# Performance work log

Hardware: AMD Instinct MI355X
Metric: run time of the kernel (lower is better)

The kernel has to match this reference:

```python
import jax, jax.numpy as jnp
from jax import lax

D_MODEL = 1024
BATCH = 8
SEQ = 2048
DEPTH = 1
DEC_BATCH = 128
DEC_SEQ = 1

N_MEM = 256
RWKV_HEAD = 64
RWKV_HEADS = D_MODEL // RWKV_HEAD
RWKV_WIDTH = RWKV_HEADS * RWKV_HEAD
DECAY_LORA = 64
AAA_LORA = 64
GATE_LORA = 128
RWKV_PROJ = 3 * RWKV_WIDTH + DECAY_LORA + AAA_LORA + GATE_LORA
GN_EPS = 64e-5
LRU_WIDTH = D_MODEL
LRU_BLOCKS = 16
LRU_BLOCK = LRU_WIDTH // LRU_BLOCKS
CONV_WIDTH = 4
LRU_C = 8.0
N_BRANCH = 2
PROJ_WIDTH = RWKV_PROJ + 2 * LRU_WIDTH + N_BRANCH * D_MODEL
XA_HEADS = 4
XA_HEAD = D_MODEL // XA_HEADS
D_FF = 2816
DN_ALPHA = (2.0 * DEPTH) ** 0.25
DN_BETA = (8.0 * DEPTH) ** -0.25
LN_EPS = 1e-5


F32 = jnp.float32


def _layer_norm(x, g, b):
    xf = x.astype(F32)
    mu = jnp.mean(xf, axis=-1, keepdims=True)
    var = jnp.mean(jnp.square(xf - mu), axis=-1, keepdims=True)
    return ((xf - mu) * lax.rsqrt(var + LN_EPS) * g.astype(F32) + b.astype(F32)).astype(x.dtype)


def _swiglu(h, wi, wo):
    u = h @ wi
    gate, up = u[..., :D_FF], u[..., D_FF:]
    return (jax.nn.silu(gate) * up) @ wo


def _rwkv_scan(S0, r, w, k, v, kk, a):
    def step(S, inp):
        r_t, w_t, k_t, v_t, kk_t, a_t = inp
        sa = jnp.einsum('bhvk,bhk->bhv', S, -kk_t)
        S = S * w_t[:, :, None, :] + sa[..., None] * (kk_t * a_t)[:, :, None, :] + v_t[..., None] * k_t[:, :, None, :]
        y = jnp.einsum('bhvk,bhk->bhv', S, r_t)
        return S, y
    xs = tuple(jnp.moveaxis(t, 1, 0) for t in (r, w, k, v, kk, a))
    S, ys = lax.scan(step, S0, xs)
    return S, jnp.moveaxis(ys, 0, 1)


def _lin_combine(c1, c2):
    a1, b1 = c1
    a2, b2 = c2
    return a1 * a2, a2 * b1 + b2


def _mixer(h, S0, shift0, h0, buf0, P):
    B, T, _ = h.shape
    H, N = RWKV_HEADS, RWKV_HEAD
    proj = h @ P['w_in']
    p_rwkv = proj[..., :RWKV_PROJ]
    p_lru = proj[..., RWKV_PROJ:RWKV_PROJ + LRU_WIDTH]
    p_gelu = proj[..., RWKV_PROJ + LRU_WIDTH:RWKV_PROJ + 2 * LRU_WIDTH]
    p_gate = proj[..., RWKV_PROJ + 2 * LRU_WIDTH:]

    prev = jnp.concatenate([shift0[:, None].astype(p_rwkv.dtype), p_rwkv[:, :-1]], axis=1)
    xs = p_rwkv + (prev - p_rwkv) * P['shift_mu']
    W = RWKV_WIDTH
    r = xs[..., :W]
    k = xs[..., W:2 * W]
    v = xs[..., 2 * W:3 * W]
    xw = xs[..., 3 * W:3 * W + DECAY_LORA]
    xa = xs[..., 3 * W + DECAY_LORA:3 * W + DECAY_LORA + AAA_LORA]
    xg = xs[..., 3 * W + DECAY_LORA + AAA_LORA:]
    wlog = -jax.nn.softplus(-(P['decay_w0'] + jnp.tanh(xw) @ P['decay_w2']).astype(F32)) - 0.5
    decay = jnp.exp(-jnp.exp(wlog))
    a = jax.nn.sigmoid((P['aaa_a0'] + xa @ P['aaa_a2']).astype(F32))
    g = jax.nn.sigmoid(xg) @ P['gate_g2']
    rf, kf, vf = r.astype(F32), k.astype(F32), v.astype(F32)
    kk = (kf * P['k_k'].astype(F32)).reshape(B, T, H, N)
    kk = kk / jnp.maximum(jnp.sqrt(jnp.sum(kk * kk, axis=-1, keepdims=True)), 1e-12)
    kf = kf * (1.0 + (a - 1.0) * P['k_a'].astype(F32))
    hd = lambda t: t.reshape(B, T, H, N)
    rh, kh, vh = hd(rf), hd(kf), hd(vf)
    S_new, y = _rwkv_scan(S0.astype(F32), rh, hd(decay), kh, vh, kk, hd(a))
    ym = jnp.mean(y, axis=-1, keepdims=True)
    yv = jnp.mean(jnp.square(y - ym), axis=-1, keepdims=True)
    yn = ((y - ym) * lax.rsqrt(yv + GN_EPS)).reshape(B, T, W) * P['gn_g'].astype(F32) + P['gn_b'].astype(F32)
    bonus = (jnp.sum(rh * kh * P['r_k'].astype(F32), axis=-1, keepdims=True) * vh).reshape(B, T, W)
    rwkv_out = ((yn + bonus) * g.astype(F32)).astype(h.dtype)

    conv_in = jnp.concatenate([buf0.astype(p_lru.dtype), p_lru], axis=1)
    xc = P['conv_b'] + sum(P['conv_w'][j] * conv_in[:, j:j + T] for j in range(CONV_WIDTH))
    new_buf = conv_in[:, -(CONV_WIDTH - 1):]
    xcb = xc.reshape(B, T, LRU_BLOCKS, LRU_BLOCK)
    gr = jax.nn.sigmoid((jnp.einsum('btnc,ncd->btnd', xcb, P['lru_wr']).reshape(B, T, LRU_WIDTH) + P['lru_br']).astype(F32))
    gi = jax.nn.sigmoid((jnp.einsum('btnc,ncd->btnd', xcb, P['lru_wi']).reshape(B, T, LRU_WIDTH) + P['lru_bi']).astype(F32))
    log_a = -LRU_C * gr * jax.nn.softplus(-P['lru_lambda'].astype(F32))
    a_t = jnp.exp(log_a)
    b_t = jnp.sqrt(-jnp.expm1(2.0 * log_a)) * gi * xc.astype(F32)
    b_t = b_t.at[:, 0].add(a_t[:, 0] * h0.astype(F32))
    _, hs = lax.associative_scan(_lin_combine, (a_t, b_t), axis=1)
    lru_out = (hs * jax.nn.gelu(p_gelu.astype(F32))).astype(h.dtype)

    gates = jax.nn.sigmoid(p_gate).reshape(B, T, N_BRANCH, D_MODEL)
    merged = gates[:, :, 0] * rwkv_out + gates[:, :, 1] * lru_out
    out = merged @ P['w_mix_out']
    return out, S_new.astype(h.dtype), p_rwkv[:, -1], hs[:, -1].astype(h.dtype), new_buf


def _xattn(h, mk, mv, wq, wo):
    B, T, _ = h.shape
    q = (h @ wq).reshape(B, T, XA_HEADS, XA_HEAD)
    s = jnp.einsum('bthd,bmhd->bhtm', q, mk).astype(F32) * (XA_HEAD ** -0.5)
    p = jax.nn.softmax(s, axis=-1).astype(h.dtype)
    o = jnp.einsum('bhtm,bmhd->bthd', p, mv).reshape(B, T, D_MODEL)
    return o @ wo


def _layer(h, mk, mv, S0, shift0, h0, buf0, P):
    h = _layer_norm(DN_ALPHA * h + 0.5 * _swiglu(h, P['ffn1_wi'], P['ffn1_wo']), P['ln_g'][0], P['ln_b'][0])
    mix, S_new, shift_new, h_new, buf_new = _mixer(h, S0, shift0, h0, buf0, P)
    h = _layer_norm(DN_ALPHA * h + mix, P['ln_g'][1], P['ln_b'][1])
    h = _layer_norm(DN_ALPHA * h + _xattn(h, mk, mv, P['xa_wq'], P['xa_wo']), P['ln_g'][2], P['ln_b'][2])
    h = _layer_norm(DN_ALPHA * h + 0.5 * _swiglu(h, P['ffn2_wi'], P['ffn2_wo']), P['ln_g'][3], P['ln_b'][3])
    return h, S_new, shift_new, h_new, buf_new


def setup_inputs(seed: int = 0) -> dict:
    key = jax.random.key(seed)
    ks = iter(jax.random.split(key, 64))
    nrm = lambda shape, scale: jax.random.normal(next(ks), shape, F32) * scale
    uni = lambda shape, lo, hi: jax.random.uniform(next(ks), shape, F32, minval=lo, maxval=hi)
    L, D, W = DEPTH, D_MODEL, RWKV_WIDTH
    inv = lambda n: float(n) ** -0.5
    lam_s = uni((L, LRU_WIDTH), 0.9, 0.999) ** (1.0 / LRU_C)
    return {
        'x_prompt': nrm((BATCH, SEQ, D), 1.0),
        'x_sample': nrm((DEC_BATCH, DEC_SEQ, D), 1.0),
        'mem_prompt': nrm((BATCH, N_MEM, D), 1.0),
        'cache_mem_k': nrm((L, DEC_BATCH, N_MEM, XA_HEADS, XA_HEAD), 1.0),
        'cache_mem_v': nrm((L, DEC_BATCH, N_MEM, XA_HEADS, XA_HEAD), 1.0),
        'state_rwkv': nrm((L, DEC_BATCH, RWKV_HEADS, RWKV_HEAD, RWKV_HEAD), 0.5),
        'state_rwkv_shift': nrm((L, DEC_BATCH, RWKV_PROJ), 1.0),
        'state_lru': nrm((L, DEC_BATCH, LRU_WIDTH), 0.5),
        'state_conv': nrm((L, DEC_BATCH, CONV_WIDTH - 1, LRU_WIDTH), 1.0),
        'ln_g': 1.0 + nrm((L, 4, D), 0.02),
        'ln_b': nrm((L, 4, D), 0.02),
        'ffn1_wi': nrm((L, D, 2 * D_FF), inv(D)),
        'ffn1_wo': nrm((L, D_FF, D), inv(D_FF) * DN_BETA),
        'ffn2_wi': nrm((L, D, 2 * D_FF), inv(D)),
        'ffn2_wo': nrm((L, D_FF, D), inv(D_FF) * DN_BETA),
        'w_in': nrm((L, D, PROJ_WIDTH), inv(D)),
        'shift_mu': uni((L, RWKV_PROJ), 0.0, 1.0),
        'decay_w0': uni((L, W), -6.0, -1.0),
        'decay_w2': nrm((L, DECAY_LORA, W), 0.1 * inv(DECAY_LORA)),
        'aaa_a0': nrm((L, W), 0.1),
        'aaa_a2': nrm((L, AAA_LORA, W), 0.1 * inv(AAA_LORA)),
        'gate_g2': nrm((L, GATE_LORA, W), inv(GATE_LORA)),
        'k_k': 0.85 + nrm((L, W), 0.02),
        'k_a': 1.0 + nrm((L, W), 0.02),
        'r_k': nrm((L, RWKV_HEADS, RWKV_HEAD), 0.1),
        'gn_g': 1.0 + nrm((L, W), 0.02),
        'gn_b': nrm((L, W), 0.02),
        'conv_w': nrm((L, CONV_WIDTH, LRU_WIDTH), inv(CONV_WIDTH)),
        'conv_b': nrm((L, LRU_WIDTH), 0.02),
        'lru_wr': nrm((L, LRU_BLOCKS, LRU_BLOCK, LRU_BLOCK), inv(LRU_BLOCK)),
        'lru_br': nrm((L, LRU_WIDTH), 0.02),
        'lru_wi': nrm((L, LRU_BLOCKS, LRU_BLOCK, LRU_BLOCK), inv(LRU_BLOCK)),
        'lru_bi': nrm((L, LRU_WIDTH), 0.02),
        'lru_lambda': jnp.log(lam_s) - jnp.log1p(-lam_s),
        'w_mix_out': nrm((L, D, D), inv(D) * DN_BETA),
        'xa_wq': nrm((L, D, D), inv(D)),
        'xa_wk': nrm((L, D, D), inv(D)),
        'xa_wv': nrm((L, D, D), inv(D)),
        'xa_wo': nrm((L, D, D), inv(D) * DN_BETA),
    }


def reference(x_prompt, x_sample, mem_prompt, cache_mem_k, cache_mem_v, state_rwkv, state_rwkv_shift,
              state_lru, state_conv, ln_g, ln_b, ffn1_wi, ffn1_wo, ffn2_wi, ffn2_wo, w_in, shift_mu,
              decay_w0, decay_w2, aaa_a0, aaa_a2, gate_g2, k_k, k_a, r_k, gn_g, gn_b, conv_w, conv_b,
              lru_wr, lru_br, lru_wi, lru_bi, lru_lambda, w_mix_out, xa_wq, xa_wk, xa_wv, xa_wo):
    dt = x_prompt.dtype
    hp, hs = x_prompt, x_sample
    p_mk, p_mv, p_S, p_sh, p_h, p_cv = [], [], [], [], [], []
    s_S, s_sh, s_h, s_cv = [], [], [], []
    for l in range(DEPTH):
        P = dict(ln_g=ln_g[l], ln_b=ln_b[l], ffn1_wi=ffn1_wi[l], ffn1_wo=ffn1_wo[l], ffn2_wi=ffn2_wi[l],
                 ffn2_wo=ffn2_wo[l], w_in=w_in[l], shift_mu=shift_mu[l], decay_w0=decay_w0[l],
                 decay_w2=decay_w2[l], aaa_a0=aaa_a0[l], aaa_a2=aaa_a2[l], gate_g2=gate_g2[l], k_k=k_k[l],
                 k_a=k_a[l], r_k=r_k[l], gn_g=gn_g[l], gn_b=gn_b[l], conv_w=conv_w[l], conv_b=conv_b[l],
                 lru_wr=lru_wr[l], lru_br=lru_br[l], lru_wi=lru_wi[l], lru_bi=lru_bi[l],
                 lru_lambda=lru_lambda[l], w_mix_out=w_mix_out[l], xa_wq=xa_wq[l], xa_wo=xa_wo[l])
        mk = (mem_prompt @ xa_wk[l]).reshape(BATCH, N_MEM, XA_HEADS, XA_HEAD)
        mv = (mem_prompt @ xa_wv[l]).reshape(BATCH, N_MEM, XA_HEADS, XA_HEAD)
        hp, S1, sh1, h1, b1 = _layer(
            hp, mk, mv,
            jnp.zeros((BATCH, RWKV_HEADS, RWKV_HEAD, RWKV_HEAD), F32),
            jnp.zeros((BATCH, RWKV_PROJ), dt),
            jnp.zeros((BATCH, LRU_WIDTH), F32),
            jnp.zeros((BATCH, CONV_WIDTH - 1, LRU_WIDTH), dt), P)
        p_mk.append(mk); p_mv.append(mv); p_S.append(S1); p_sh.append(sh1); p_h.append(h1); p_cv.append(b1)
# ... rest of the reference not shown
```

## Files before the change

kernel.hip:

```cpp
#include <hip/hip_runtime.h>
#include <hip/hip_cooperative_groups.h>
#include <cstdio>
#include <cstdint>
namespace cg = cooperative_groups;

#define LAS __attribute__((address_space(3)))
typedef unsigned short bf16_t;
typedef short bf16x8 __attribute__((ext_vector_type(8)));
typedef float f32x4 __attribute__((ext_vector_type(4)));
typedef float f32x2 __attribute__((ext_vector_type(2)));
typedef unsigned u32x4 __attribute__((ext_vector_type(4)));
typedef unsigned u32x2 __attribute__((ext_vector_type(2)));

constexpr int D = 1024, T = 2048, NB = 8, MP = NB * T, NS = 128, MT = MP + NS, FF = 2816, RP = 3328, PW = 7424;
constexpr int NWAVES = 8, NTHR = 512;
constexpr float DN_ALPHA = 1.189207115002721f;
constexpr float LN_EPS = 1e-5f, GN_EPS = 64e-5f;

constexpr size_t MiB = 1u << 20;
constexpr size_t WS_WI = 1 * MiB, WS_WO = 12 * MiB, WS_WIN = 19 * MiB, WS_WMIX = 34 * MiB, WS_WQ = 36 * MiB, WS_WOX = 38 * MiB, WS_WKV = 40 * MiB,
                 WS_LORAT = 44 * MiB, WS_LRUT = 46 * MiB, WS_MEMB = 47 * MiB, WS_KB = 51 * MiB, WS_VT = 55 * MiB, WS_HB = 60 * MiB, WS_PRE = 93 * MiB,
                 WS_PR = 158 * MiB, WS_PL = 263 * MiB, WS_GG = 296 * MiB, WS_SG0 = 329 * MiB, WS_GI = 362 * MiB, WS_WD = 395 * MiB, WS_AA = 428 * MiB,
                 WS_G = 461 * MiB, WS_L = 494 * MiB, WS_END = 503 * MiB;
static_assert(WS_G - WS_AA == WS_AA - WS_WD, "WD/AA/G spacing");
// ... 432 lines not shown
#pragma unroll
        for (unsigned j = 0; j < 16; ++j) { const unsigned c = xb_ld(&bar[XB_XCNT(j)]); sum += c; cnt += (c > 0u) ? 1u : 0u; mine = (j == x) ? c : mine; }
        if (sum == G) break;
        __builtin_amdgcn_s_sleep(1);
        if ((++sp & 255u) == 0u) { if (xb_ld(&bar[XB_TMO])) break; if (sp > XB_SPIN_CAP) { atomicAdd(&bar[XB_TMO], 1u); break; } }
    }
    nloc = mine > 0u ? mine : 1u; nx = cnt > 0u ? cnt : 1u;
}
__device__ __forceinline__ void xcd_barrier(unsigned* bar, volatile LAS unsigned* st) {
    asm volatile("s_waitcnt vmcnt(0) lgkmcnt(0)" ::: "memory");
    __syncthreads();
    if (threadIdx.x == 0) {
        __builtin_amdgcn_s_waitcnt(0);
        const unsigned x = xb_xcc_id();
        unsigned nloc = st[0], nx = st[1];
        if (nloc == 0u) { xcd_barrier_complete(bar, x, nloc, nx); st[0] = nloc; st[1] = nx; }
        const unsigned old = xb_add(&bar[XB_XSUB(x)], 1u);
        const unsigned gen = old / nloc;
        if (old + 1u == (gen + 1u) * nloc) {
            __builtin_amdgcn_fence(__ATOMIC_RELEASE, "agent");
            asm volatile("s_waitcnt vmcnt(0)" ::: "memory");
            const unsigned og = xb_add(&bar[XB_TOP], 1u);
            const unsigned tg = og / nx;
            if (og + 1u == (tg + 1u) * nx) xb_add(&bar[XB_TOPGEN], 1u);
            else XB_SPIN(xb_ld(&bar[XB_TOPGEN]) == tg, bar);
            __builtin_amdgcn_fence(__ATOMIC_ACQUIRE, "agent");
            xb_add(&bar[XB_XGEN(x)], 1u);
            asm volatile("s_waitcnt vmcnt(0)" ::: "memory");
        } else {
            XB_SPIN(xb_ld(&bar[XB_XGEN(x)]) == gen, bar);
            __builtin_amdgcn_fence(__ATOMIC_ACQUIRE, "agent");
            asm volatile("s_waitcnt vmcnt(0)" ::: "memory");
        }
    }
    __syncthreads();
}

#define PH_IDS const int tid = opaque(threadIdx.x), lane = tid & 63, wave = __builtin_amdgcn_readfirstlane(tid >> 6), gw = bx * NWAVES + wave, gt = bx * NTHR + tid; (void)lane; (void)gw; (void)gt; PH_PTRS
#define PH_PTRS \
    unsigned char* ws = args.ws; float* out = args.out; \
    bf16_t *WI = (bf16_t*)(ws + WS_WI), *WO = (bf16_t*)(ws + WS_WO), *WIN = (bf16_t*)(ws + WS_WIN), *WMIX = (bf16_t*)(ws + WS_WMIX), *WQ = (bf16_t*)(ws + WS_WQ), *WOX = (bf16_t*)(ws + WS_WOX), \
           *WKV = (bf16_t*)(ws + WS_WKV), *LORAT = (bf16_t*)(ws + WS_LORAT), *LRUT = (bf16_t*)(ws + WS_LRUT), *MEMB = (bf16_t*)(ws + WS_MEMB), *KB = (bf16_t*)(ws + WS_KB), *VT = (bf16_t*)(ws + WS_VT), \
           *HB = (bf16_t*)(ws + WS_HB), *PR = (bf16_t*)(ws + WS_PR), *PL = (bf16_t*)(ws + WS_PL), *GG = (bf16_t*)(ws + WS_GG), *SG0 = (bf16_t*)(ws + WS_SG0), *GI = (bf16_t*)(ws + WS_GI), \
           *WD = (bf16_t*)(ws + WS_WD), *AA = (bf16_t*)(ws + WS_AA), *GB = (bf16_t*)(ws + WS_G), *LB = (bf16_t*)(ws + WS_L); \
    bf16_t *ACT = PR, *XC = HB, *MB = HB, *GR = PL, *LO = GI, *QB = PL, *PB = GG, *OB = SG0; \
    float *PRE = (float*)(ws + WS_PRE), *Y = PRE, *H = out; \
    (void)WI; (void)WO; (void)WIN; (void)WMIX; (void)WQ; (void)WOX; (void)WKV; (void)LORAT; (void)LRUT; (void)MEMB; (void)KB; (void)VT; (void)HB; (void)PR; (void)PL; (void)GG; (void)SG0; (void)GI; \
    (void)WD; (void)AA; (void)GB; (void)LB; (void)ACT; (void)XC; (void)MB; (void)GR; (void)LO; (void)QB; (void)PB; (void)OB; (void)PRE; (void)Y; (void)H;
#define INP(k) (args.in[k])
#ifndef PHSEL
#define PHSEL(k) true
#endif
template <int ph>
__device__ __forceinline__ void run_phase(const Args& args, LAS unsigned char* lds, const int G, const int bx, const bool fin = true) {
    const int ngw = G * NWAVES, ngt = G * NTHR; (void)ngw; (void)ngt;
    switch (ph) {
    case 0: if (PHSEL(0)) { PH_IDS
        const float *x_prompt = INP(0), *x_sample = INP(1), *mem_prompt = INP(2), *decay_w2 = INP(18), *aaa_a2 = INP(20), *gate_g2 = INP(21), *lru_wr = INP(29), *lru_wi = INP(31);
        LAS float* scr = (LAS float*)(lds + wave * 16384);
        constexpr int I_WI = 16 * (2 * FF / 32), I_WO = (FF / 64) * 32, I_WIN = 16 * (PW / 32), I_SQ = 16 * 32;
        constexpr int NIT = I_WI + I_WO + I_WIN + 5 * I_SQ;
        for (int it = gw; it < NIT; it += ngw) {
            int r = it;
            if (r < I_WI) { transpose_item(INP(11), D, 2 * FF, WI, 1, scr, r, lane); continue; } r -= I_WI;
            if (r < I_WO) { transpose_item(INP(12), FF, D, WO, 0, scr, r, lane); continue; } r -= I_WO;
            if (r < I_WIN) { transpose_item(INP(15), D, PW, WIN, 2, scr, r, lane); continue; } r -= I_WIN;
            if (r < I_SQ) { transpose_item(INP(34), D, D, WMIX, 0, scr, r, lane); continue; } r -= I_SQ;
            if (r < I_SQ) { transpose_item(INP(35), D, D, WQ, 0, scr, r, lane); continue; } r -= I_SQ;
            if (r < I_SQ) { transpose_item(INP(36), D, D, WKV, 0, scr, r, lane); continue; } r -= I_SQ;
            if (r < I_SQ) { transpose_item(INP(37), D, D, WKV + (size_t)D * D, 0, scr, r, lane); continue; } r -= I_SQ;
            transpose_item(INP(38), D, D, WOX, 0, scr, r, lane);
        }
        for (int i = gt; i < 3072 * 256; i += ngt) { const int n = i >> 8, k = i & 255; float v = 0.f;
            if (n < 1024) { if (k < 64) v = decay_w2[k * 1024 + n]; } else if (n < 2048) { if (k >= 64 && k < 128) v = aaa_a2[(k - 64) * 1024 + (n - 1024)]; } else { if (k >= 128) v = gate_g2[(k - 128) * 1024 + (n - 2048)]; }
            LORAT[i] = f2bf(v); }
        for (int i = gt; i < 2048 * 256; i += ngt) { const int n = i >> 8, k = i & 255; const int q = n >> 8, bj = (n >> 7) & 1, j = n & 127;
            const int c = 128 * q + j, nb = c >> 6, d = c & 63; const int cin = 256 * (q >> 1) + k; float v = 0.f;
            if ((cin >> 6) == nb) v = (bj ? lru_wi : lru_wr)[(nb * 64 + (cin & 63)) * 64 + d];
            LRUT[i] = f2bf(v); }
        for (int i = gt; i < MT * D / 4; i += ngt) { const f32x4 v = (i < MP * D / 4) ? ((const f32x4*)x_prompt)[i] : ((const f32x4*)x_sample)[i - MP * D / 4];
            ((f32x4*)H)[i] = v; ((u32x2*)HB)[i] = pack4(v); }
        for (int i = gt; i < NB * 256 * D / 4; i += ngt) ((u32x2*)MEMB)[i] = pack4(((const f32x4*)mem_prompt)[i]);
    } break;

    case 1: case 16: if (PHSEL(1)) { PH_IDS
        { pg8::Gemm g{HB, WI, D, D, D}; pg8::Sched S; S.init(MP / 256, 2 * FF / 256, G, bx, 0, D, D); pg8::EpiSwiglu E{ACT}; pg8::gemm_phase(lds, g, S, E); }
        skinny<true>(HB, D, WI, D, D, 0, 2 * FF / 256, 0, bx, G, tid, [&](int row, int tile, int cin, f32x4 a, f32x4 b) {
            f32x4 o = (f32x4){silu(a[0]) * b[0], silu(a[1]) * b[1], silu(a[2]) * b[2], silu(a[3]) * b[3]};
            *(u32x2*)(ACT + (size_t)row * FF + tile * 128 + cin) = pack4(o); });
        if (ph == 1) {
        { pg8::Gemm g{MEMB, WKV, D, D, D}; pg8::Sched S; S.init(8, 8, G, bx, 0, D, D); pg8::EpiKV E{out + O_PMK, out + O_PMV, KB}; pg8::gemm_phase(lds, g, S, E); }
        { pg8::Gemm g{WKV + (size_t)D * D, MEMB, D, D, D}; pg8::Sched S; S.init(4, 8, G, bx, 0, D, D); pg8::EpiBf16 E{VT, NB * 256, 1.0f}; pg8::gemm_phase(lds, g, S, E); }
        }
    } break;
    case 2: case 17: if (PHSEL(2)) { PH_IDS
        { pg8::Gemm g{ACT, WO, FF, FF, FF}; pg8::Sched S; S.init(MP / 256, D / 256, G, bx, 0, FF, FF); pg8::EpiResid E{H, PRE, 0.5f}; pg8::gemm_phase(lds, g, S, E); }
        skinny<false>(ACT, FF, WO, FF, FF, 0, D / 256, 0, bx, G, tid, [&](int row, int tile, int cin, f32x4 a, f32x4) {
            const size_t off = (size_t)row * D + tile * 256 + cin; *(f32x4*)(PRE + off) = *(const f32x4*)(H + off) * DN_ALPHA + a * 0.5f; });
    } break;
    case 3: case 10: case 15: case 18: if (PHSEL(3)) { PH_IDS
        const float *ln_g = INP(9), *ln_b = INP(10);
        const int li = ph == 3 ? 0 : (ph == 10 ? 1 : (ph == 15 ? 2 : 3));
        ln_pass(PRE, ln_g + li * D, ln_b + li * D, H, ph == 18 ? (bf16_t*)nullptr : HB, gw, ngw, lane);
    } break;
    case 4: if (PHSEL(4)) { PH_IDS
        { pg8::Gemm g{HB, WIN, D, D, D}; pg8::Sched S; S.init(MP / 256, PW / 256, G, bx, 0, D, D); pg8::EpiProj E{PR, PL, GG, SG0}; pg8::gemm_phase(lds, g, S, E); }
        skinny<false>(HB, D, WIN, D, D, 0, 17, 0, bx, G, tid, [&](int row, int tile, int cin, f32x4 a, f32x4) {
            if (tile < 13) *(u32x2*)(PR + (size_t)row * RP + tile * 256 + cin) = pack4(a); else *(u32x2*)(PL + (size_t)row * D + (tile - 13) * 256 + cin) = pack4(a); });
        skinny<false>(HB, D, WIN, D, D, 25, 29, 0, bx, G, tid, [&](int row, int tile, int cin, f32x4 a, f32x4) {
            *(u32x2*)(SG0 + (size_t)row * D + (tile - 25) * 256 + cin) = pack4((f32x4){sigm(a[0]), sigm(a[1]), sigm(a[2]), sigm(a[3])}); });
        skinny<true>(HB, D, WIN, D, D, 17, 25, 0, bx, G, tid, [&](int row, int tile, int cin, f32x4 a, f32x4 b) {
            *(u32x2*)(GG + (size_t)row * D + (tile - 17) * 128 + cin) = pack4((f32x4){gelu_t(a[0]) * sigm(b[0]), gelu_t(a[1]) * sigm(b[1]), gelu_t(a[2]) * sigm(b[2]), gelu_t(a[3]) * sigm(b[3])}); });
    } break;
    case 5: if (PHSEL(5)) { PH_IDS
        const float *state_shift = INP(6), *state_conv = INP(8), *shift_mu = INP(16), *conv_w = INP(27), *conv_b = INP(28);
        for (int row = gw; row < MT; row += ngw) {
            const bool smp = row >= MP; const int t = row & (T - 1), b = row >> 11, si = row - MP;
            { const int c = 3072 + 4 * lane; const f32x4 p = unpack4(*(const u32x2*)(PR + (size_t)row * RP + c));
              f32x4 pv = (f32x4){0.f, 0.f, 0.f, 0.f};
              if (smp) pv = *(const f32x4*)(state_shift + (size_t)si * RP + c); else if (t > 0) pv = unpack4(*(const u32x2*)(PR + (size_t)(row - 1) * RP + c));
              const f32x4 mu = *(const f32x4*)(shift_mu + c); f32x4 xs = p + (pv - p) * mu;
              if (lane < 16) xs = (f32x4){tanh_(xs[0]), tanh_(xs[1]), tanh_(xs[2]), tanh_(xs[3])}; else if (lane >= 32) xs = (f32x4){sigm(xs[0]), sigm(xs[1]), sigm(xs[2]), sigm(xs[3])};
              *(u32x2*)(LB + (size_t)row * 256 + 4 * lane) = pack4(xs); }
#pragma unroll
            for (int j = 0; j < 4; ++j) { const int c = 256 * j + 4 * lane;
                const f32x4 p3 = unpack4(*(const u32x2*)(PL + (size_t)row * D + c));
                f32x4 p0 = (f32x4){0.f, 0.f, 0.f, 0.f}, p1 = p0, p2 = p0;
                if (smp) { p0 = *(const f32x4*)(state_conv + ((size_t)si * 3 + 0) * D + c); p1 = *(const f32x4*)(state_conv + ((size_t)si * 3 + 1) * D + c); p2 = *(const f32x4*)(state_conv + ((size_t)si * 3 + 2) * D + c); }
                else { if (t >= 3) p0 = unpack4(*(const u32x2*)(PL + (size_t)(row - 3) * D + c)); if (t >= 2) p1 = unpack4(*(const u32x2*)(PL + (size_t)(row - 2) * D + c)); if (t >= 1) p2 = unpack4(*(const u32x2*)(PL + (size_t)(row - 1) * D + c)); }
                const f32x4 xc = *(const f32x4*)(conv_b + c) + *(const f32x4*)(conv_w + c) * p0 + *(const f32x4*)(conv_w + D + c) * p1 + *(const f32x4*)(conv_w + 2 * D + c) * p2 + *(const f32x4*)(conv_w + 3 * D + c) * p3;
                *(u32x2*)(XC + (size_t)row * D + c) = pack4(xc);
                if (smp) { *(f32x4*)(out + O_SCONV + ((size_t)si * 3 + 0) * D + c) = p1; *(f32x4*)(out + O_SCONV + ((size_t)si * 3 + 1) * D + c) = p2; *(f32x4*)(out + O_SCONV + ((size_t)si * 3 + 2) * D + c) = p3; }
                else if (t >= T - 3) *(f32x4*)(out + O_PCONV + ((size_t)b * 3 + (t - (T - 3))) * D + c) = p3; }
            if (smp || t == T - 1) { float* dst = smp ? out + O_SSHIFT + (size_t)si * RP : out + O_PSHIFT + (size_t)b * RP;
                for (int c = 4 * lane; c < RP; c += 256) *(f32x4*)(dst + c) = unpack4(*(const u32x2*)(PR + (size_t)row * RP + c)); }
        }
    } break;
    case 6: if (PHSEL(6)) { PH_IDS
        const float *decay_w0 = INP(17), *aaa_a0 = INP(19), *lru_br = INP(30), *lru_bi = INP(32);
        { pg8::Gemm g{LB, LORAT, 256, 256, 256}; pg8::Sched S; S.init(MP / 256, 12, G, bx, 0, 256, 256); pg8::EpiLora E{WD, AA, GB, decay_w0, aaa_a0}; pg8::gemm_phase(lds, g, S, E); }
        { pg8::Gemm g{XC, LRUT, D, 256, 256}; pg8::Sched S; S.init(MP / 256, 8, G, bx, 1, D, 256); pg8::EpiLru E{GR, GI, lru_br, lru_bi}; pg8::gemm_phase(lds, g, S, E); }
        skinny<false>(LB, 256, LORAT, 256, 256, 0, 12, 0, bx, G, tid, [&](int row, int tile, int cin, f32x4 a, f32x4) {
            const int kind = tile >> 2, c = (tile & 3) * 256 + cin; f32x4 o = a;
            if (kind == 0) { const f32x4 bb = *(const f32x4*)(decay_w0 + c); o = (f32x4){decay_e(a[0] + bb[0]), decay_e(a[1] + bb[1]), decay_e(a[2] + bb[2]), decay_e(a[3] + bb[3])}; }
            else if (kind == 1) { const f32x4 bb = *(const f32x4*)(aaa_a0 + c); o = (f32x4){sigm(a[0] + bb[0]), sigm(a[1] + bb[1]), sigm(a[2] + bb[2]), sigm(a[3] + bb[3])}; }
            bf16_t* base = WD + (size_t)kind * ((WS_AA - WS_WD) / 2); *(u32x2*)(base + (size_t)row * D + c) = pack4(o); });
        skinny<true>(XC, D, LRUT, 256, 256, 0, 8, 1, bx, G, tid, [&](int row, int tile, int cin, f32x4 a, f32x4 b) {
            const int c = tile * 128 + cin; const f32x4 b0 = *(const f32x4*)(lru_br + c), b1 = *(const f32x4*)(lru_bi + c);
            *(u32x2*)(GR + (size_t)row * D + c) = pack4((f32x4){sigm(a[0] + b0[0]), sigm(a[1] + b0[1]), sigm(a[2] + b0[2]), sigm(a[3] + b0[3])});
            *(u32x2*)(GI + (size_t)row * D + c) = pack4((f32x4){sigm(b[0] + b1[0]), sigm(b[1] + b1[1]), sigm(b[2] + b1[2]), sigm(b[3] + b1[3])}); });
    } break;
    case 7: if (PHSEL(7)) { PH_IDS
        const float *state_rwkv = INP(5), *state_shift = INP(6), *state_lru = INP(7), *shift_mu = INP(16), *k_k = INP(22), *k_a = INP(23), *lru_lambda = INP(33);
        constexpr int TC = 32;
        LAS float* VEC = (LAS float*)lds;
        LAS float* SC = (LAS float*)(lds + 6 * TC * 64 * 4);
        LAS float* YB = (LAS float*)(lds + 6 * TC * 64 * 4 + 1024);
        for (int unit = bx; unit < 256; unit += G) {
            const int b = unit >> 5, h = (unit >> 1) & 15, half = unit & 1;
            const int tt = tid >> 4, cgq = tid & 15, chb = h * 64 + 4 * cgq;
            const f32x4 mu_r = *(const f32x4*)(shift_mu + chb), mu_k = *(const f32x4*)(shift_mu + 1024 + chb), mu_v = *(const f32x4*)(shift_mu + 2048 + chb),
                        kkc = *(const f32x4*)(k_k + chb), kac = *(const f32x4*)(k_a + chb);
            const int rowl = 4 * wave + (lane >> 4), kq = lane & 15, srow = 32 * half + rowl;
            f32x4 S = (f32x4){0.f, 0.f, 0.f, 0.f};
            u32x2 q_r, q_k, q_v, q_rp, q_kp, q_vp, q_e, q_a;
            auto issue = [&](int chunk) {
                const int tg = chunk * TC + tt; const size_t row = (size_t)b * T + tg; const bf16_t* base = PR + row * RP + chb;
                q_r = *(const u32x2*)(base); q_k = *(const u32x2*)(base + 1024); q_v = *(const u32x2*)(base + 2048);
                if (tg > 0) { q_rp = *(const u32x2*)(base - RP); q_kp = *(const u32x2*)(base - RP + 1024); q_vp = *(const u32x2*)(base - RP + 2048); }
                else { q_rp = (u32x2){0u, 0u}; q_kp = q_rp; q_vp = q_rp; }
                q_e = *(const u32x2*)(WD + row * D + chb); q_a = *(const u32x2*)(AA + row * D + chb);
            };
            issue(0);
            for (int chunk = 0; chunk < T / TC; ++chunk) {
                {
                    const f32x4 pr = unpack4(q_r), pk = unpack4(q_k), pv = unpack4(q_v);
                    const f32x4 r = pr + (unpack4(q_rp) - pr) * mu_r, k = pk + (unpack4(q_kp) - pk) * mu_k, v = pv + (unpack4(q_vp) - pv) * mu_v;
                    const f32x4 e = unpack4(q_e), a = unpack4(q_a);
                    const f32x4 w = (f32x4){__expf(-e[0]), __expf(-e[1]), __expf(-e[2]), __expf(-e[3])};
                    f32x4 kk = k * kkc; const float n2 = red16(dot4(kk, kk)); kk = kk * (1.0f / fmaxf(sqrtf(n2), 1e-12f));
                    const f32x4 kp = k * (1.0f + (a - 1.0f) * kac), bv = kk * a, wrv = w * r;
                    const float br = red16(dot4(bv, r)), kr = red16(dot4(kp, r));
                    const int o = tt * 64 + 4 * cgq;
                    *(LAS f32x4*)(VEC + 0 * TC * 64 + o) = -kk; *(LAS f32x4*)(VEC + 1 * TC * 64 + o) = wrv; *(LAS f32x4*)(VEC + 2 * TC * 64 + o) = w;
                    *(LAS f32x4*)(VEC + 3 * TC * 64 + o) = bv; *(LAS f32x4*)(VEC + 4 * TC * 64 + o) = kp; *(LAS f32x4*)(VEC + 5 * TC * 64 + o) = v;
                    if (cgq == 0) *(LAS f32x2*)(SC + 2 * tt) = (f32x2){br, kr};
                }
                __syncthreads();
                if (chunk + 1 < T / TC) issue(chunk + 1);
#pragma unroll 4
                for (int t = 0; t < TC; ++t) {
                    const int o = t * 64 + 4 * kq;
                    const f32x4 nk = *(const LAS f32x4*)(VEC + 0 * TC * 64 + o), wrv = *(const LAS f32x4*)(VEC + 1 * TC * 64 + o), wv = *(const LAS f32x4*)(VEC + 2 * TC * 64 + o),
                                bv = *(const LAS f32x4*)(VEC + 3 * TC * 64 + o), kv = *(const LAS f32x4*)(VEC + 4 * TC * 64 + o);
                    const float vv = VEC[5 * TC * 64 + t * 64 + srow]; const f32x2 sc = *(const LAS f32x2*)(SC + 2 * t);
                    const float sa = red16(dot4(S, nk)), z = red16(dot4(S, wrv));
                    const float y = z + sa * sc.x + vv * sc.y;
                    S = S * wv + bv * sa + kv * vv;
                    if (kq == 0) YB[t * 32 + rowl] = y;
                }
                __syncthreads();
                { const int t2 = tid >> 4, r2 = (tid & 15) * 2;
                  *(f32x2*)(Y + ((size_t)b * T + chunk * TC + t2) * D + h * 64 + 32 * half + r2) = *(const LAS f32x2*)(YB + t2 * 32 + r2); }
            }
            *(f32x4*)(out + O_PRWKV + (((size_t)b * 16 + h) * 64 + srow) * 64 + 4 * kq) = S;
            __syncthreads();
        }
        if (fin) {
            LAS float* V1 = (LAS float*)(lds + wave * 2048);
            const int cgq = lane & 15;
            for (int un = gw; un < NS * 16; un += ngw) {
                const int i = un >> 4, h = un & 15, chb = h * 64 + 4 * cgq; const size_t row = (size_t)MP + i;
                const bf16_t* base = PR + row * RP + chb; const float* sb = state_shift + (size_t)i * RP + chb;
                const f32x4 pr = unpack4(*(const u32x2*)(base)), pk = unpack4(*(const u32x2*)(base + 1024)), pv = unpack4(*(const u32x2*)(base + 2048));
                const f32x4 r = pr + (*(const f32x4*)(sb) - pr) * *(const f32x4*)(shift_mu + chb), k = pk + (*(const f32x4*)(sb + 1024) - pk) * *(const f32x4*)(shift_mu + 1024 + chb),
                            v = pv + (*(const f32x4*)(sb + 2048) - pv) * *(const f32x4*)(shift_mu + 2048 + chb);
                const f32x4 e = unpack4(*(const u32x2*)(WD + row * D + chb)), a = unpack4(*(const u32x2*)(AA + row * D + chb));
                const f32x4 w = (f32x4){__expf(-e[0]), __expf(-e[1]), __expf(-e[2]), __expf(-e[3])};
                f32x4 kk = k * *(const f32x4*)(k_k + chb); const float n2 = red16(dot4(kk, kk)); kk = kk * (1.0f / fmaxf(sqrtf(n2), 1e-12f));
                const f32x4 kp = k * (1.0f + (a - 1.0f) * *(const f32x4*)(k_a + chb)), bv = kk * a, wrv = w * r;
                const float br = red16(dot4(bv, r)), kr = red16(dot4(kp, r));
                if (lane < 16) *(LAS f32x4*)(V1 + 320 + 4 * cgq) = v;
                asm volatile("s_waitcnt lgkmcnt(0)" ::: "memory");
                const f32x4 nk = -kk;
                const size_t sbase = ((size_t)i * 16 + h) * 4096;
#pragma unroll 4
                for (int rg = 0; rg < 16; ++rg) {
                    const int srow = 4 * rg + (lane >> 4);
                    f32x4 S = *(const f32x4*)(state_rwkv + sbase + srow * 64 + 4 * cgq);
                    const float vv = V1[320 + srow];
                    const float sa = red16(dot4(S, nk)), z = red16(dot4(S, wrv));
                    const float y = z + sa * br + vv * kr;
                    S = S * w + bv * sa + kp * vv;
                    *(f32x4*)(out + O_SRWKV + sbase + srow * 64 + 4 * cgq) = S;
                    if (cgq == 0) Y[row * D + h * 64 + srow] = y;
                }
                asm volatile("s_waitcnt lgkmcnt(0)" ::: "memory");
            }
        }
        __syncthreads();
        if (fin) {
            LAS f32x2* sA = (LAS f32x2*)lds; LAS f32x2* sB = (LAS f32x2*)(lds + 4096);
            for (int unit = bx; unit < 128; unit += G) {
                const int b = unit >> 4, l32 = tid & 31, ch = (unit & 15) * 64 + 2 * l32, seg = tid >> 5, t0 = seg * 128;
                const f32x2 lam = *(const f32x2*)(lru_lambda + ch); const float sp0 = softplus_(-lam.x), sp1 = softplus_(-lam.y);
                const size_t base = ((size_t)b * T + t0) * D + ch;
                float A0 = 1.f, B0 = 0.f, A1 = 1.f, B1 = 0.f;
#pragma unroll 8
                for (int t = 0; t < 128; ++t) { const size_t o = base + (size_t)t * D;
                    const unsigned gr = *(const unsigned*)(GR + o), gi = *(const unsigned*)(GI + o), xc = *(const unsigned*)(XC + o);
                    const float la0 = -8.0f * __uint_as_float(gr << 16) * sp0, la1 = -8.0f * __uint_as_float(gr & 0xffff0000u) * sp1;
                    const float a0 = __expf(la0), a1 = __expf(la1);
                    const float b0 = sqrtf(fmaxf(1.0f - a0 * a0, 0.f)) * __uint_as_float(gi << 16) * __uint_as_float(xc << 16);
                    const float b1 = sqrtf(fmaxf(1.0f - a1 * a1, 0.f)) * __uint_as_float(gi & 0xffff0000u) * __uint_as_float(xc & 0xffff0000u);
                    A0 *= a0; B0 = a0 * B0 + b0; A1 *= a1; B1 = a1 * B1 + b1; }
                sA[seg * 32 + l32] = (f32x2){A0, A1}; sB[seg * 32 + l32] = (f32x2){B0, B1};
                __syncthreads();
                float h0 = 0.f, h1 = 0.f;
                for (int s2 = 0; s2 < seg; ++s2) { const f32x2 a = sA[s2 * 32 + l32], bb = sB[s2 * 32 + l32]; h0 = a.x * h0 + bb.x; h1 = a.y * h1 + bb.y; }
#pragma unroll 8
                for (int t = 0; t < 128; ++t) { const size_t o = base + (size_t)t * D;
                    const unsigned gr = *(const unsigned*)(GR + o), gi = *(const unsigned*)(GI + o), xc = *(const unsigned*)(XC + o), gg = *(const unsigned*)(GG + o);
                    const float la0 = -8.0f * __uint_as_float(gr << 16) * sp0, la1 = -8.0f * __uint_as_float(gr & 0xffff0000u) * sp1;
                    const float a0 = __expf(la0), a1 = __expf(la1);
                    const float b0 = sqrtf(fmaxf(1.0f - a0 * a0, 0.f)) * __uint_as_float(gi << 16) * __uint_as_float(xc << 16);
                    const float b1 = sqrtf(fmaxf(1.0f - a1 * a1, 0.f)) * __uint_as_float(gi & 0xffff0000u) * __uint_as_float(xc & 0xffff0000u);
                    h0 = a0 * h0 + b0; h1 = a1 * h1 + b1;
                    *(unsigned*)(LO + o) = cvt_pk_bf16(h0 * __uint_as_float(gg << 16), h1 * __uint_as_float(gg & 0xffff0000u)); }
                if (seg == 15) *(f32x2*)(out + O_PLRU + (size_t)b * D + ch) = (f32x2){h0, h1};
                __syncthreads();
            }
            for (int i = gt; i < NS * D; i += ngt) { const int ch = i & (D - 1); const size_t o = (size_t)MP * D + i;
                const float sp = softplus_(-lru_lambda[ch]);
                const float gr = bf2f(GR[o]), gi = bf2f(GI[o]), xc = bf2f(XC[o]), gg = bf2f(GG[o]);
                const float la = -8.0f * gr * sp, a = __expf(la), bb = sqrtf(fmaxf(-expm1f(2.0f * la), 0.f)) * gi * xc;
                const float hst = a * state_lru[i] + bb; out[O_SLRU + i] = hst; LO[o] = f2bf(hst * gg); }
        }
    } break;
    case 8: if (PHSEL(8)) { PH_IDS
        const float *state_shift = INP(6), *shift_mu = INP(16), *k_a = INP(23), *r_k = INP(24), *gn_g = INP(25), *gn_b = INP(26);
        for (int row = gw; row < MT; row += ngw) {
            const bool smp = row >= MP; const int t = row & (T - 1), si = row - MP;
#pragma unroll
            for (int j = 0; j < 4; ++j) { const int c = 256 * j + 4 * lane;
                const bf16_t* base = PR + (size_t)row * RP + c;
                const f32x4 pr = unpack4(*(const u32x2*)(base)), pk = unpack4(*(const u32x2*)(base + 1024)), pv = unpack4(*(const u32x2*)(base + 2048));
                f32x4 qr = (f32x4){0.f, 0.f, 0.f, 0.f}, qk = qr, qv = qr;
                if (smp) { const float* sb = state_shift + (size_t)si * RP + c; qr = *(const f32x4*)(sb); qk = *(const f32x4*)(sb + 1024); qv = *(const f32x4*)(sb + 2048); }
                else if (t > 0) { qr = unpack4(*(const u32x2*)(base - RP)); qk = unpack4(*(const u32x2*)(base - RP + 1024)); qv = unpack4(*(const u32x2*)(base - RP + 2048)); }
                const f32x4 r = pr + (qr - pr) * *(const f32x4*)(shift_mu + c), k = pk + (qk - pk) * *(const f32x4*)(shift_mu + 1024 + c), v = pv + (qv - pv) * *(const f32x4*)(shift_mu + 2048 + c);
                const f32x4 a = unpack4(*(const u32x2*)(AA + (size_t)row * D + c));
                const f32x4 kp = k * (1.0f + (a - 1.0f) * *(const f32x4*)(k_a + c));
                const float bon = red16(dot4(r * kp, *(const f32x4*)(r_k + c)));
                const f32x4 y = *(const f32x4*)(Y + (size_t)row * D + c);
                const float mean = red16((y.x + y.y) + (y.z + y.w)) * (1.0f / 64.0f);
                const f32x4 dy = y - mean; const float var = red16(dot4(dy, dy)) * (1.0f / 64.0f);
                const f32x4 yn = dy * (1.0f / sqrtf(var + GN_EPS)) * *(const f32x4*)(gn_g + c) + *(const f32x4*)(gn_b + c);
                const f32x4 gg = unpack4(*(const u32x2*)(GB + (size_t)row * D + c)), s0 = unpack4(*(const u32x2*)(SG0 + (size_t)row * D + c)), lo_ = unpack4(*(const u32x2*)(LO + (size_t)row * D + c));
                const f32x4 mg = s0 * ((yn + v * bon) * gg) + lo_;
                *(u32x2*)(MB + (size_t)row * D + c) = pack4(mg); }
        }
        __syncthreads();
        { LAS float* scr = (LAS float*)(lds + wave * 16384);
          constexpr int I_WI = 16 * (2 * FF / 32), I_WO = (FF / 64) * 32;
          for (int it = gw; it < I_WI + I_WO; it += ngw) { if (it < I_WI) transpose_item(INP(13), D, 2 * FF, WI, 1, scr, it, lane); else transpose_item(INP(14), FF, D, WO, 0, scr, it - I_WI, lane); } }
    } break;
    case 9: case 14: if (PHSEL(9)) { PH_IDS
        const bf16_t* Am = ph == 9 ? MB : OB; const bf16_t* Wt = ph == 9 ? WMIX : WOX;
        { pg8::Gemm g{Am, Wt, D, D, D}; pg8::Sched S; S.init(MP / 256, D / 256, G, bx, 0, D, D); pg8::EpiResid E{H, PRE, 1.0f}; pg8::gemm_phase(lds, g, S, E); }
        skinny<false>(Am, D, Wt, D, D, 0, D / 256, 0, bx, G, tid, [&](int row, int tile, int cin, f32x4 a, f32x4) {
            const size_t off = (size_t)row * D + tile * 256 + cin; *(f32x4*)(PRE + off) = *(const f32x4*)(H + off) * DN_ALPHA + a; });
    } break;
    case 11: if (PHSEL(11)) { PH_IDS
        const float qs = 0.0625f * 1.4426950408889634f;
        { pg8::Gemm g{HB, WQ, D, D, D}; pg8::Sched S; S.init(MP / 256, D / 256, G, bx, 0, D, D); pg8::EpiBf16 E{QB, D, qs}; pg8::gemm_phase(lds, g, S, E); }
        skinny<false>(HB, D, WQ, D, D, 0, D / 256, 0, bx, G, tid, [&](int row, int tile, int cin, f32x4 a, f32x4) { *(u32x2*)(QB + (size_t)row * D + tile * 256 + cin) = pack4(a * qs); });
    } break;
    case 12: if (PHSEL(12)) { PH_IDS
        const float *cache_k = INP(3), *cache_v = INP(4);
        { pg8::Gemm g{QB, KB, D, D, 256}; pg8::Sched S; S.init(MP / 256, 4, G, bx, 2, D, D); pg8::EpiSoftmax E{PB}; pg8::gemm_phase(lds, g, S, E); }
        __syncthreads();
        LAS float* sS = (LAS float*)lds;
        LAS float* sO = (LAS float*)(lds + 4096);
        for (int un = bx; un < NS * 4; un += G) {
            const int i = un >> 2, h = un & 3;
            const f32x4 q = unpack4(*(const u32x2*)(QB + (size_t)(MP + i) * D + h * 256 + 4 * lane));
            const float* kb = cache_k + ((size_t)i * 256 * 4 + h) * 256 + 4 * lane;
            const float* vb = cache_v + ((size_t)i * 256 * 4 + h) * 256 + 4 * lane;
#pragma unroll 8
            for (int mm = 0; mm < 32; ++mm) { const int m = wave * 32 + mm; const f32x4 kx = *(const f32x4*)(kb + (size_t)m * 1024);
                const float s = wave_sum(dot4(q, kx)); if (lane == 0) sS[m] = s; }
            __syncthreads();
            float mx = -3.0e38f;
#pragma unroll
            for (int j = 0; j < 4; ++j) mx = fmaxf(mx, sS[lane + 64 * j]);
            mx = wave_max(mx);
            float sum = 0.f;
#pragma unroll
            for (int j = 0; j < 4; ++j) sum += __builtin_amdgcn_exp2f(sS[lane + 64 * j] - mx);
            sum = wave_sum(sum); const float inv = 1.0f / sum;
            f32x4 o = (f32x4){0.f, 0.f, 0.f, 0.f};
#pragma unroll 8
            for (int mm = 0; mm < 32; ++mm) { const int m = wave * 32 + mm; const f32x4 vx = *(const f32x4*)(vb + (size_t)m * 1024);
                const float p = __builtin_amdgcn_exp2f(sS[m] - mx) * inv; o = o + vx * p; }
            *(LAS f32x4*)(sO + wave * 256 + 4 * lane) = o;
            __syncthreads();
            if (tid < 256) { float acc = 0.f;
#pragma unroll
                for (int w8 = 0; w8 < 8; ++w8) acc += sO[w8 * 256 + tid];
                OB[(size_t)(MP + i) * D + h * 256 + tid] = f2bf(acc); }
            __syncthreads();
        }
    } break;
    case 13: if (PHSEL(13)) { PH_IDS pg8::Gemm g{PB, VT, D, NB * 256, 256}; pg8::Sched S; S.init(MP / 256, 4, G, bx, 3, D, NB * 256); pg8::EpiBf16 E{OB, D, 1.0f}; pg8::gemm_phase(lds, g, S, E); } break;
    default: break;
    }
}

// ... 49 lines not shown
```

Measured before the change: 2.549 ms.

## Warp-specialize RWKV-7 prompt scan into producer/consumer waves with double-buffered LDS

Splits the block's 8 waves into 4 producer waves, which load projections, derive the per-token vectors and write Y, and 4 consumer waves, which run the sequential state recurrence. LDS is double-buffered so the scan over one chunk overlaps with derivation of the next, removing one barrier per chunk. Each consumer lane now holds 8 state columns as packed f32x2 with 8-lane DPP reductions and explicitly software-pipelined LDS loads. Only half the waves now do the serial scan, each with more per-lane work, so the gain depends on the latency hidden outweighing that.

```diff
diff --git a/kernel.hip b/kernel.hip
--- a/kernel.hip
+++ b/kernel.hip
@@ -608,58 +608,102 @@
     } break;
     case 7: if (PHSEL(7)) { PH_IDS
         const float *state_rwkv = INP(5), *state_shift = INP(6), *state_lru = INP(7), *shift_mu = INP(16), *k_k = INP(22), *k_a = INP(23), *lru_lambda = INP(33);
-        constexpr int TC = 32;
-        LAS float* VEC = (LAS float*)lds;
-        LAS float* SC = (LAS float*)(lds + 6 * TC * 64 * 4);
-        LAS float* YB = (LAS float*)(lds + 6 * TC * 64 * 4 + 1024);
+        constexpr int TC = 32, VB = 6 * TC * 64;
+        LAS float* VECb = (LAS float*)lds;
+        LAS float* SCb = (LAS float*)(lds + 2 * VB * 4);
+        LAS float* YBb = (LAS float*)(lds + 2 * VB * 4 + 512);
         for (int unit = bx; unit < 256; unit += G) {
             const int b = unit >> 5, h = (unit >> 1) & 15, half = unit & 1;
-            const int tt = tid >> 4, cgq = tid & 15, chb = h * 64 + 4 * cgq;
-            const f32x4 mu_r = *(const f32x4*)(shift_mu + chb), mu_k = *(const f32x4*)(shift_mu + 1024 + chb), mu_v = *(const f32x4*)(shift_mu + 2048 + chb),
-                        kkc = *(const f32x4*)(k_k + chb), kac = *(const f32x4*)(k_a + chb);
-            const int rowl = 4 * wave + (lane >> 4), kq = lane & 15, srow = 32 * half + rowl;
-            f32x4 S = (f32x4){0.f, 0.f, 0.f, 0.f};
-            u32x2 q_r, q_k, q_v, q_rp, q_kp, q_vp, q_e, q_a;
+            const bool producer = wave >= 4;
+            const int ptid = tid & 255, tt0 = ptid >> 4, cgq = ptid & 15, chb = h * 64 + 4 * cgq;
+            f32x4 mu_r, mu_k, mu_v, kkc, kac;
+            u32x2 q_r[2], q_k[2], q_v[2], q_rp[2], q_kp[2], q_vp[2], q_e[2], q_a[2];
             auto issue = [&](int chunk) {
-                const int tg = chunk * TC + tt; const size_t row = (size_t)b * T + tg; const bf16_t* base = PR + row * RP + chb;
-                q_r = *(const u32x2*)(base); q_k = *(const u32x2*)(base + 1024); q_v = *(const u32x2*)(base + 2048);
-                if (tg > 0) { q_rp = *(const u32x2*)(base - RP); q_kp = *(const u32x2*)(base - RP + 1024); q_vp = *(const u32x2*)(base - RP + 2048); }
-                else { q_rp = (u32x2){0u, 0u}; q_kp = q_rp; q_vp = q_rp; }
-                q_e = *(const u32x2*)(WD + row * D + chb); q_a = *(const u32x2*)(AA + row * D + chb);
+#pragma unroll
+                for (int it = 0; it < 2; ++it) {
+                    const int tg = chunk * TC + tt0 + 16 * it; const size_t row = (size_t)b * T + tg; const bf16_t* base = PR + row * RP + chb;
+                    q_r[it] = *(const u32x2*)(base); q_k[it] = *(const u32x2*)(base + 1024); q_v[it] = *(const u32x2*)(base + 2048);
+                    if (tg > 0) { q_rp[it] = *(const u32x2*)(base - RP); q_kp[it] = *(const u32x2*)(base - RP + 1024); q_vp[it] = *(const u32x2*)(base - RP + 2048); }
+                    else { q_rp[it] = (u32x2){0u, 0u}; q_kp[it] = q_rp[it]; q_vp[it] = q_rp[it]; }
+                    q_e[it] = *(const u32x2*)(WD + row * D + chb); q_a[it] = *(const u32x2*)(AA + row * D + chb);
+                }
             };
-            issue(0);
-            for (int chunk = 0; chunk < T / TC; ++chunk) {
-                {
-                    const f32x4 pr = unpack4(q_r), pk = unpack4(q_k), pv = unpack4(q_v);
-                    const f32x4 r = pr + (unpack4(q_rp) - pr) * mu_r, k = pk + (unpack4(q_kp) - pk) * mu_k, v = pv + (unpack4(q_vp) - pv) * mu_v;
-                    const f32x4 e = unpack4(q_e), a = unpack4(q_a);
+            auto derive = [&](int buf) {
+                LAS float* V = VECb + buf * VB;
+#pragma unroll
+                for (int it = 0; it < 2; ++it) {
+                    const int tt = tt0 + 16 * it;
+                    const f32x4 pr = unpack4(q_r[it]), pk = unpack4(q_k[it]), pv = unpack4(q_v[it]);
+                    const f32x4 r = pr + (unpack4(q_rp[it]) - pr) * mu_r, k = pk + (unpack4(q_kp[it]) - pk) * mu_k, v = pv + (unpack4(q_vp[it]) - pv) * mu_v;
+                    const f32x4 e = unpack4(q_e[it]), a = unpack4(q_a[it]);
                     const f32x4 w = (f32x4){__expf(-e[0]), __expf(-e[1]), __expf(-e[2]), __expf(-e[3])};
                     f32x4 kk = k * kkc; const float n2 = red16(dot4(kk, kk)); kk = kk * (1.0f / fmaxf(sqrtf(n2), 1e-12f));
                     const f32x4 kp = k * (1.0f + (a - 1.0f) * kac), bv = kk * a, wrv = w * r;
                     const float br = red16(dot4(bv, r)), kr = red16(dot4(kp, r));
                     const int o = tt * 64 + 4 * cgq;
-                    *(LAS f32x4*)(VEC + 0 * TC * 64 + o) = -kk; *(LAS f32x4*)(VEC + 1 * TC * 64 + o) = wrv; *(LAS f32x4*)(VEC + 2 * TC * 64 + o) = w;
-                    *(LAS f32x4*)(VEC + 3 * TC * 64 + o) = bv; *(LAS f32x4*)(VEC + 4 * TC * 64 + o) = kp; *(LAS f32x4*)(VEC + 5 * TC * 64 + o) = v;
-                    if (cgq == 0) *(LAS f32x2*)(SC + 2 * tt) = (f32x2){br, kr};
+                    *(LAS f32x4*)(V + 0 * TC * 64 + o) = -kk; *(LAS f32x4*)(V + 1 * TC * 64 + o) = wrv; *(LAS f32x4*)(V + 2 * TC * 64 + o) = w;
+                    *(LAS f32x4*)(V + 3 * TC * 64 + o) = bv; *(LAS f32x4*)(V + 4 * TC * 64 + o) = kp; *(LAS f32x4*)(V + 5 * TC * 64 + o) = v;
+                    if (cgq == 0) *(LAS f32x2*)(SCb + buf * TC * 2 + 2 * tt) = (f32x2){br, kr};
+                }
+            };
+            auto storeY = [&](int chunk, int buf) {
+                const int t2 = ptid >> 3, r4 = (ptid & 7) * 4;
+                *(f32x4*)(Y + ((size_t)b * T + chunk * TC + t2) * D + h * 64 + 32 * half + r4) = *(const LAS f32x4*)(YBb + buf * TC * 32 + t2 * 32 + r4);
+            };
+            const int r8 = lane >> 3, kq = lane & 7, rowl = 8 * (wave & 3) + r8, srow = 32 * half + rowl;
+            f32x2 S0 = (f32x2){0.f, 0.f}, S1 = S0, S2 = S0, S3 = S0;
+            if (producer) {
+                mu_r = *(const f32x4*)(shift_mu + chb); mu_k = *(const f32x4*)(shift_mu + 1024 + chb); mu_v = *(const f32x4*)(shift_mu + 2048 + chb);
+                kkc = *(const f32x4*)(k_k + chb); kac = *(const f32x4*)(k_a + chb);
+                issue(0); derive(0); issue(1);
+            }
+            __syncthreads();
+            for (int chunk = 0; chunk < T / TC; ++chunk) {
+                const int buf = chunk & 1;
+                if (producer) {
+                    if (chunk > 0) storeY(chunk - 1, buf ^ 1);
+                    if (chunk + 1 < T / TC) { derive(buf ^ 1); if (chunk + 2 < T / TC) issue(chunk + 2); }
+                } else {
+                    const LAS float* V = VECb + buf * VB + 8 * kq; const LAS float* SCp = SCb + buf * TC * 2; LAS float* YBp = YBb + buf * TC * 32 + rowl;
+                    const LAS float* Vv = VECb + buf * VB + 5 * TC * 64 + srow;
+#define SCAN_LOAD(X, t_) const LAS float* p##X = V + (t_) * 64; \
+                        f32x4 nkA##X = *(const LAS f32x4*)(p##X), nkB##X = *(const LAS f32x4*)(p##X + 4), wrA##X = *(const LAS f32x4*)(p##X + 1 * TC * 64), wrB##X = *(const LAS f32x4*)(p##X + 1 * TC * 64 + 4), \
+                              wA##X = *(const LAS f32x4*)(p##X + 2 * TC * 64), wB##X = *(const LAS f32x4*)(p##X + 2 * TC * 64 + 4), bA##X = *(const LAS f32x4*)(p##X + 3 * TC * 64), bB##X = *(const LAS f32x4*)(p##X + 3 * TC * 64 + 4), \
+                              kA##X = *(const LAS f32x4*)(p##X + 4 * TC * 64), kB##X = *(const LAS f32x4*)(p##X + 4 * TC * 64 + 4); float vv##X = Vv[(t_) * 64];
+#define SCAN_STEP(X, t_) { const f32x2 sc = *(const LAS f32x2*)(SCp + 2 * (t_)); \
+                        f32x2 da = S0 * (f32x2){nkA##X[0], nkA##X[1]}; da = S1 * (f32x2){nkA##X[2], nkA##X[3]} + da; da = S2 * (f32x2){nkB##X[0], nkB##X[1]} + da; da = S3 * (f32x2){nkB##X[2], nkB##X[3]} + da; \
+                        f32x2 dz = S0 * (f32x2){wrA##X[0], wrA##X[1]}; dz = S1 * (f32x2){wrA##X[2], wrA##X[3]} + dz; dz = S2 * (f32x2){wrB##X[0], wrB##X[1]} + dz; dz = S3 * (f32x2){wrB##X[2], wrB##X[3]} + dz; \
+                        float sa = da.x + da.y, z = dz.x + dz.y; \
+                        sa += dppf<0xB1>(sa); z += dppf<0xB1>(z); sa += dppf<0x4E>(sa); z += dppf<0x4E>(z); sa += dppf<0x141>(sa); z += dppf<0x141>(z); \
+                        const float y = z + sa * sc.x + vv##X * sc.y; const f32x2 sa2 = (f32x2){sa, sa}, vv2 = (f32x2){vv##X, vv##X}; \
+                        S0 = S0 * (f32x2){wA##X[0], wA##X[1]} + (f32x2){bA##X[0], bA##X[1]} * sa2 + (f32x2){kA##X[0], kA##X[1]} * vv2; \
+                        S1 = S1 * (f32x2){wA##X[2], wA##X[3]} + (f32x2){bA##X[2], bA##X[3]} * sa2 + (f32x2){kA##X[2], kA##X[3]} * vv2; \
+                        S2 = S2 * (f32x2){wB##X[0], wB##X[1]} + (f32x2){bB##X[0], bB##X[1]} * sa2 + (f32x2){kB##X[0], kB##X[1]} * vv2; \
+                        S3 = S3 * (f32x2){wB##X[2], wB##X[3]} + (f32x2){bB##X[2], bB##X[3]} * sa2 + (f32x2){kB##X[2], kB##X[3]} * vv2; \
+                        if (kq == 0) YBp[(t_) * 32] = y; }
+                    { SCAN_LOAD(a, 0)
+#pragma unroll 1
+                      for (int t = 0; t < TC; t += 2) {
+                          SCAN_LOAD(b, t + 1)
+                          __builtin_amdgcn_sched_barrier(0);
+                          SCAN_STEP(a, t)
+                          __builtin_amdgcn_sched_barrier(0);
+                          { const LAS float* pn = V + (t + 2) * 64;
+                            nkAa = *(const LAS f32x4*)(pn); nkBa = *(const LAS f32x4*)(pn + 4); wrAa = *(const LAS f32x4*)(pn + 1 * TC * 64); wrBa = *(const LAS f32x4*)(pn + 1 * TC * 64 + 4);
+                            wAa = *(const LAS f32x4*)(pn + 2 * TC * 64); wBa = *(const LAS f32x4*)(pn + 2 * TC * 64 + 4); bAa = *(const LAS f32x4*)(pn + 3 * TC * 64); bBa = *(const LAS f32x4*)(pn + 3 * TC * 64 + 4);
+                            kAa = *(const LAS f32x4*)(pn + 4 * TC * 64); kBa = *(const LAS f32x4*)(pn + 4 * TC * 64 + 4); vva = Vv[(t + 2) * 64]; }
+                          __builtin_amdgcn_sched_barrier(0);
+                          SCAN_STEP(b, t + 1)
+                          __builtin_amdgcn_sched_barrier(0);
+                      } }
+#undef SCAN_LOAD
+#undef SCAN_STEP
                 }
                 __syncthreads();
-                if (chunk + 1 < T / TC) issue(chunk + 1);
-#pragma unroll 4
-                for (int t = 0; t < TC; ++t) {
-                    const int o = t * 64 + 4 * kq;
-                    const f32x4 nk = *(const LAS f32x4*)(VEC + 0 * TC * 64 + o), wrv = *(const LAS f32x4*)(VEC + 1 * TC * 64 + o), wv = *(const LAS f32x4*)(VEC + 2 * TC * 64 + o),
-                                bv = *(const LAS f32x4*)(VEC + 3 * TC * 64 + o), kv = *(const LAS f32x4*)(VEC + 4 * TC * 64 + o);
-                    const float vv = VEC[5 * TC * 64 + t * 64 + srow]; const f32x2 sc = *(const LAS f32x2*)(SC + 2 * t);
-                    const float sa = red16(dot4(S, nk)), z = red16(dot4(S, wrv));
-                    const float y = z + sa * sc.x + vv * sc.y;
-                    S = S * wv + bv * sa + kv * vv;
-                    if (kq == 0) YB[t * 32 + rowl] = y;
-                }
-                __syncthreads();
-                { const int t2 = tid >> 4, r2 = (tid & 15) * 2;
-                  *(f32x2*)(Y + ((size_t)b * T + chunk * TC + t2) * D + h * 64 + 32 * half + r2) = *(const LAS f32x2*)(YB + t2 * 32 + r2); }
             }
-            *(f32x4*)(out + O_PRWKV + (((size_t)b * 16 + h) * 64 + srow) * 64 + 4 * kq) = S;
+            if (producer) storeY(T / TC - 1, 1);
+            else { float* sp = out + O_PRWKV + (((size_t)b * 16 + h) * 64 + srow) * 64 + 8 * kq;
+                   *(f32x4*)(sp) = (f32x4){S0.x, S0.y, S1.x, S1.y}; *(f32x4*)(sp + 4) = (f32x4){S2.x, S2.y, S3.x, S3.y}; }
             __syncthreads();
         }
         if (fin) {
```

Result: faster. 2.399 ms (-5.9%).
